# Kernel tuning notes

Measured on AMD Instinct MI355X. Metric: run time of the kernel, lower is better.

Reference implementation:

```python
import math
import jax, jax.numpy as jnp
from jax import lax

D_MODEL = 1024
BATCH = 16
SEQ = 2048
DEPTH = 4

GRID_W = 64
CTX_LEN = 256
N_MIXERS = 3
N_MOD = 9
D_FF = 2816
MACARON_W = 0.5
NORM_EPS = 1e-6
NEG_INF = -1e9

DA_HEADS = 8
DA_HEAD_DIM = 64
DA_Q_BLOCK = 128
ROPE_BASE = 10000.0
ROPE_PAIRS = DA_HEAD_DIM // 4

NA_HEADS = 16
NA_HEAD_DIM = D_MODEL // NA_HEADS
NA_ROWS = 8
NA_COLS = 16

RW_HEAD = 64
RW_HEADS = D_MODEL // RW_HEAD
RW_DECAY_LORA = 64
RW_AAA_LORA = 64
RW_GATE_LORA = 160
RW_LN_EPS = 64e-5


def _rmsnorm(h, g):
    hf = h.astype(jnp.float32)
    hf = hf * lax.rsqrt(jnp.mean(hf * hf, axis=-1, keepdims=True) + NORM_EPS)
    return hf.astype(h.dtype) * g


def _modulate(h, shift, scale):
    return h * (1 + scale) + shift


def _ffn_sublayer(h, mod, g_pre, g_post, w_in, w_out):
    shift, scale, gate = mod
    u = _modulate(_rmsnorm(h, g_pre), shift, scale)
    a, b = jnp.split(u @ w_in, 2, axis=-1)
    y = (jax.nn.silu(a) * b) @ w_out
    return h + MACARON_W * gate * _rmsnorm(y, g_post)


def _axial_rope_tables(seq_len):
    t = jnp.arange(seq_len)
    pos = jnp.stack([t // GRID_W, t % GRID_W], axis=-1).astype(jnp.float32)
    freq = ROPE_BASE ** (-jnp.arange(ROPE_PAIRS, dtype=jnp.float32) / ROPE_PAIRS)
    ang = pos[:, :, None] * freq
    return jnp.cos(ang), jnp.sin(ang)


def _axial_rope(x, cos, sin):
    d = x.shape[-1]
    xr = x.reshape(x.shape[:-1] + (2, 2, d // 4))
    x1, x2 = xr[..., 0, :], xr[..., 1, :]
    bshape = (cos.shape[0],) + (1,) * (x.ndim - 3) + (2, d // 4)
    c = cos.reshape(bshape).astype(x.dtype)
    s = sin.reshape(bshape).astype(x.dtype)
    return jnp.stack([x1 * c - x2 * s, x2 * c + x1 * s], axis=-2).reshape(x.shape)


def _attend(q, k, v):
    s = jnp.einsum('bthd,bkhd->bhtk', q, k).astype(jnp.float32)
    p = jax.nn.softmax(s, axis=-1).astype(v.dtype)
    return jnp.einsum('bhtk,bkhd->bthd', p, v)


def _diff_attend(q, k, v, lam):
    s = jnp.einsum('bthjd,bkhjd->bhjtk', q, k).astype(jnp.float32)
    p = jax.nn.softmax(s, axis=-1)
    p = p[:, :, 0] - lam.astype(jnp.float32) * p[:, :, 1]
    return jnp.einsum('bhtk,bkhe->bthe', p.astype(v.dtype), v)


def _diff_attention(uc, ux, w_in, w_out, lam_vec, subln_g, lam_init, cos, sin, need_ctx):
    B, S, D = ux.shape
    H, d = DA_HEADS, DA_HEAD_DIM

    def proj(u):
        L = u.shape[1]
        q, k, v = jnp.split(u @ w_in, 3, axis=-1)
        return (q.reshape(B, L, H, 2, d) * d ** -0.5, k.reshape(B, L, H, 2, d), v.reshape(B, L, H, 2 * d))

    qc, kc, vc = proj(uc)
    qx, kx, vx = proj(ux)
    qx = _axial_rope(qx, cos, sin)
    kx = _axial_rope(kx, cos, sin)
    lam = (jnp.exp(jnp.sum(lam_vec[0] * lam_vec[1])) - jnp.exp(jnp.sum(lam_vec[2] * lam_vec[3]))
           + lam_init)
    k_all = jnp.concatenate([kc, kx], axis=1)
    v_all = jnp.concatenate([vc, vx], axis=1)
    nb = S // DA_Q_BLOCK
    qb = jnp.moveaxis(qx.reshape(B, nb, DA_Q_BLOCK, H, 2, d), 1, 0)
    ox = lax.map(lambda q: _diff_attend(q, k_all, v_all, lam), qb)
    ox = jnp.moveaxis(ox, 0, 1).reshape(B, S, H, 2 * d)

    def out(o):
        o = _rmsnorm(o, subln_g) * (1 - lam_init)
        return o.reshape(o.shape[0], o.shape[1], H * 2 * d) @ w_out

    yx = out(ox)
    yc = out(_diff_attend(qc, kc, vc, lam)) if need_ctx else None
    return yc, yx


def _neighbourhood_attention(uc, ux, w_in, w_out, rpb, need_ctx):
    B, S, D = ux.shape
    C = uc.shape[1]
    H, d = NA_HEADS, NA_HEAD_DIM
    rows = S // GRID_W
    kr = min(NA_ROWS, rows)

    def proj(u):
        L = u.shape[1]
        q, k, v = jnp.split(u @ w_in, 3, axis=-1)
        return q.reshape(B, L, H, d) * d ** -0.5, k.reshape(B, L, H, d), v.reshape(B, L, H, d)

    qc, kc, vc = proj(uc)
    qx, kx, vx = proj(ux)
    q_grid = qx.reshape(B, rows, GRID_W, H, d)
    k_grid = kx.reshape(B, rows, GRID_W, H, d)
    v_grid = vx.reshape(B, rows, GRID_W, H, d)
    col = jnp.arange(GRID_W)
    col_start = jnp.clip(col - NA_COLS // 2, 0, GRID_W - NA_COLS)
    col_in = (col[None, :] >= col_start[:, None]) & (col[None, :] < col_start[:, None] + NA_COLS)
    col_off = jnp.clip(col[None, :] - col[:, None] + NA_COLS - 1, 0, 2 * NA_COLS - 2)
    col_bias = jnp.where(col_in, rpb[:, :, col_off].astype(jnp.float32), NEG_INF)

    def row_block(r):
        rs = jnp.clip(r - kr // 2, 0, rows - kr)
        q = lax.dynamic_index_in_dim(q_grid, r, axis=1, keepdims=False)
        kb = lax.dynamic_slice_in_dim(k_grid, rs, kr, axis=1)
        vb = lax.dynamic_slice_in_dim(v_grid, rs, kr, axis=1)
        bias = jnp.swapaxes(col_bias[:, rs + jnp.arange(kr) - r + NA_ROWS - 1], 1, 2)
        s_lat = jnp.einsum('bqhd,brkhd->bhqrk', q, kb).astype(jnp.float32) + bias
        s_ctx = jnp.einsum('bqhd,bchd->bhqc', q, kc).astype(jnp.float32)
        s = jnp.concatenate([s_ctx, s_lat.reshape(B, H, GRID_W, kr * GRID_W)], axis=-1)
        p = jax.nn.softmax(s, axis=-1).astype(vx.dtype)
        p_ctx = p[..., :C]
        p_lat = p[..., C:].reshape(B, H, GRID_W, kr, GRID_W)
        return (jnp.einsum('bhqc,bchd->bqhd', p_ctx, vc)
                + jnp.einsum('bhqrk,brkhd->bqhd', p_lat, vb))

    ox = lax.map(row_block, jnp.arange(rows))
    yx = jnp.moveaxis(ox, 0, 1).reshape(B, S, D) @ w_out
    yc = _attend(qc, kc, vc).reshape(B, C, D) @ w_out if need_ctx else None
    return yc, yx


def _rwkv7_prep(u, mu, w_in, w0, w1, w2, a0, a1, a2, g1, g2, k_k, k_a):
    B, L, D = u.shape
    H, N = RW_HEADS, RW_HEAD
    f32 = jnp.float32
    zero = jnp.zeros_like(u[:, :1])
    xx = 0.5 * (jnp.concatenate([zero, u[:, :-1]], axis=1) + jnp.concatenate([u[:, 1:], zero], axis=1)) - u
    xr, xw, xk, xv, xa, xg = [u + xx * mu[j] for j in range(6)]
    w_r, w_k, w_v = jnp.split(w_in, 3, axis=1)
    r = xr @ w_r
    k = xk @ w_k
    v = xv @ w_v
    lora_w = jnp.einsum('zblr,zrd->zbld', jnp.tanh(jnp.einsum('bld,zdr->zblr', xw, w1)), w2)
    w_log = -jax.nn.softplus(-(w0[:, None, None, :] + lora_w).astype(f32)) - 0.5
    decay = jnp.exp(-jnp.exp(w_log))
    a = jax.nn.sigmoid(a0[:, None, None, :]
                       + jnp.einsum('zblr,zrd->zbld', jnp.einsum('bld,zdr->zblr', xa, a1), a2))
    g = jax.nn.sigmoid(xg @ g1) @ g2
    kk = (k * k_k).reshape(B, L, H, N).astype(f32)
    kk = kk / jnp.maximum(jnp.linalg.norm(kk, axis=-1, keepdims=True), 1e-12)
    kd = k[None] * (1 + (a - 1) * k_a)

    def heads(t):
        return t.reshape(t.shape[:-1] + (H, N)).astype(f32)

    def two(t):
        return jnp.broadcast_to(t, (2,) + t.shape)

    def orient(t):
        t = jnp.stack([t[0], jnp.flip(t[1], axis=1)])
        return jnp.moveaxis(t, 2, 0)

    scan_in = (orient(two(heads(r))), orient(heads(decay)), orient(heads(kd)),
               orient(two(heads(v))), orient(two(-kk)), orient(kk[None] * heads(a)))
    return scan_in, (r, kd, v, g)


def _wkv7_scan(state0, r, w, k, v, a, b):
    def step(S, inp):
        rt, wt, kt, vt, at, bt = inp
        sa = jnp.einsum('zbhvk,zbhk->zbhv', S, at)
        S = S * wt[..., None, :] + sa[..., :, None] * bt[..., None, :] + vt[..., :, None] * kt[..., None, :]
        return S, jnp.einsum('zbhvk,zbhk->zbhv', S, rt)
    return lax.scan(step, state0, (r, w, k, v, a, b))


def _rwkv7_readout(y, r, kd, v, g, r_k, ln_g, ln_b, w_out):
    B, L, D = r.shape
    H, N = RW_HEADS, RW_HEAD
    y = jnp.moveaxis(y, 0, 2)
    y = y[0] + jnp.flip(y[1], axis=1)
    mean = jnp.mean(y, axis=-1, keepdims=True)
    var = jnp.mean(jnp.square(y - mean), axis=-1, keepdims=True)
    y = ((y - mean) * lax.rsqrt(var + RW_LN_EPS)).reshape(B, L, D).astype(r.dtype) * ln_g + ln_b
    rh = r.reshape(B, L, H, N)
    kh = (kd[0] + kd[1]).reshape(B, L, H, N)
    bonus = jnp.sum(rh * kh * r_k, axis=-1, keepdims=True) * v.reshape(B, L, H, N)
    return ((y + bonus.reshape(B, L, D)) * g) @ w_out


def _rwkv7_mixer(uc, ux, mu, w_in, w_out, w0, w1, w2, a0, a1, a2, g1, g2, k_k, k_a, r_k,
                 ln_g, ln_b, need_ctx):
    B = ux.shape[0]
    in_c, aux_c = _rwkv7_prep(uc, mu, w_in, w0, w1, w2, a0, a1, a2, g1, g2, k_k, k_a)
    in_x, aux_x = _rwkv7_prep(ux, mu, w_in, w0, w1, w2, a0, a1, a2, g1, g2, k_k, k_a)
    s0 = jnp.zeros((2, B, RW_HEADS, RW_HEAD, RW_HEAD), jnp.float32)
    s_ctx, y_c = _wkv7_scan(s0, *in_c)
    _, y_x = _wkv7_scan(s_ctx, *in_x)
    yx = _rwkv7_readout(y_x, *aux_x, r_k, ln_g, ln_b, w_out)
    yc = _rwkv7_readout(y_c, *aux_c, r_k, ln_g, ln_b, w_out) if need_ctx else None
    return yc, yx


def setup_inputs(seed: int = 0) -> dict:
    key = jax.random.key(seed)
    ks = iter(jax.random.split(key, 48))
    f32 = jnp.float32
    D, F = D_MODEL, D_FF
    n_a, n_b, n_c = [len(range(m, DEPTH, N_MIXERS)) for m in range(N_MIXERS)]

    def nrm(shape, scale):
        return jax.random.normal(next(ks), shape, f32) * scale

    def gain(shape):
        return 1.0 + nrm(shape, 0.05)

    return {
        'x': nrm((BATCH, SEQ, D), 1.0),
        'c': nrm((BATCH, D), 1.0),
        'ctx': nrm((BATCH, CTX_LEN, D), 1.0),
        'c_ctx': nrm((D,), 1.0),
        'ada_w': nrm((DEPTH, D, N_MOD * D), 0.5 * D ** -0.5),
        'ada_b': nrm((DEPTH, N_MOD * D), 0.02),
        'norm_g': gain((DEPTH, 6, D)),
        'ffn_w_in': nrm((DEPTH, 2, D, 2 * F), D ** -0.5),
        'ffn_w_out': nrm((DEPTH, 2, F, D), F ** -0.5),
        'da_w_in': nrm((n_a, D, 3 * D), D ** -0.5),
        'da_w_out': nrm((n_a, D, D), D ** -0.5),
        'da_lambda': nrm((n_a, 4, DA_HEAD_DIM), 0.1),
        'da_subln_g': gain((n_a, 2 * DA_HEAD_DIM)),
        'na_w_in': nrm((n_b, D, 3 * D), D ** -0.5),
        'na_w_out': nrm((n_b, D, D), D ** -0.5),
        'na_rpb': nrm((n_b, NA_HEADS, 2 * NA_ROWS - 1, 2 * NA_COLS - 1), 0.2),
        'rw_mu': jax.random.uniform(next(ks), (n_c, 6, D), f32),
        'rw_w_in': nrm((n_c, D, 3 * D), D ** -0.5),
        'rw_w_out': nrm((n_c, D, D), D ** -0.5),
        'rw_w0': jax.random.uniform(next(ks), (n_c, 2, D), f32, -6.0, -1.0),
        'rw_w1': nrm((n_c, 2, D, RW_DECAY_LORA), D ** -0.5),
        'rw_w2': nrm((n_c, 2, RW_DECAY_LORA, D), 0.1 * RW_DECAY_LORA ** -0.5),
# ... rest of the reference not shown
```

## Files before the change

### kernel.hip

```cpp
#include <hip/hip_runtime.h>
#include <hip/hip_cooperative_groups.h>
#include <cstdio>
#include <cstdint>
namespace cg = cooperative_groups;
#ifndef REP_MASK
#define REP_MASK 0
#endif

#define LAS __attribute__((address_space(3)))
#define DI __device__ __forceinline__
typedef unsigned short bf16_t;
typedef short bf16x8 __attribute__((ext_vector_type(8)));
typedef short s16x4 __attribute__((ext_vector_type(4)));
typedef float f32x2 __attribute__((ext_vector_type(2)));
typedef float f32x4 __attribute__((ext_vector_type(4)));
typedef float f32x16 __attribute__((ext_vector_type(16)));
typedef unsigned u32x4 __attribute__((ext_vector_type(4)));
typedef unsigned u32x2 __attribute__((ext_vector_type(2)));
typedef __bf16 bf2_t __attribute__((ext_vector_type(2)));

constexpr int DM = 1024, NB = 16, SEQ = 2048, CTX = 256, LROW = 2304, MROWS = NB * LROW, FF = 2816, NMOD = 9216;
constexpr float NORM_EPS = 1e-6f;
constexpr float LOG2E = 1.4426950408889634f;
constexpr float QSCALE = 0.125f * LOG2E;
// ... 374 lines not shown
            float ss = 0.f;
#pragma unroll
            for (int j = 0; j < 4; ++j) ss += (h[j].x * h[j].x + h[j].y * h[j].y) + (h[j].z * h[j].z + h[j].w * h[j].w);
            const float rstd = 1.f / sqrtf(wave_sum(ss) * (1.f / DM) + NORM_EPS);
            bf16_t* ur = P.U + (size_t)row * P.ldu + l4;
#pragma unroll
            for (int j = 0; j < 4; ++j) { const f32x4 u = ((h[j] * rstd) * gpr[j]) * scl[j] + shf[j];
                *(u32x2*)(ur + 256 * j) = (u32x2){pk2(u.x, u.y), pk2(u.z, u.w)}; }
        }
    }
#undef RP_ADDR
#undef RP_LOAD
}

DI void xx_pass(Frame& F, unsigned char* ws) {
    bf16_t* U = (bf16_t*)(ws + WS_U);
    for (int row = F.gw; row < MROWS; row += F.NGW) {
        const int t = row % LROW;
        const bool first = (t == 0) || (t == CTX), lastr = (t == CTX - 1) || (t == LROW - 1);
        const bf16_t* ur = U + (size_t)row * 2048 + 8 * F.lane;
#pragma unroll
        for (int j = 0; j < 2; ++j) {
            const u32x4 c = *(const u32x4*)(ur + 512 * j);
            u32x4 p = {0u, 0u, 0u, 0u}, n = {0u, 0u, 0u, 0u};
            if (!first) p = *(const u32x4*)(ur - 2048 + 512 * j);
            if (!lastr) n = *(const u32x4*)(ur + 2048 + 512 * j);
            u32x4 o;
#pragma unroll
            for (int e = 0; e < 4; ++e) { const float lo = 0.5f * (bflo(p[e]) + bflo(n[e])) - bflo(c[e]); const float hi = 0.5f * (bfhi(p[e]) + bfhi(n[e])) - bfhi(c[e]); o[e] = pk2(lo, hi); }
            *(u32x4*)((bf16_t*)ur + 1024 + 512 * j) = o;
        }
    }
}

DI f32x16 mfma32(bf16x8 a, bf16x8 b, f32x16 c) { return __builtin_amdgcn_mfma_f32_32x32x16_bf16(a, b, c, 0, 0, 0); }
DI bf16x8 pack8(const f32x16& x, int s) { u32x4 p; p.x = pk2(x[8 * s], x[8 * s + 1]); p.y = pk2(x[8 * s + 2], x[8 * s + 3]); p.z = pk2(x[8 * s + 4], x[8 * s + 5]); p.w = pk2(x[8 * s + 6], x[8 * s + 7]); return __builtin_bit_cast(bf16x8, p); }
typedef short v4i16_t __attribute__((ext_vector_type(4)));
DI s16x4 vtr(LAS const unsigned char* p) { return __builtin_bit_cast(s16x4, __builtin_amdgcn_ds_read_tr16_b64_v4i16((LAS v4i16_t*)p)); }
DI float max3f(float a, float b, float c) { return __builtin_fmaxf(__builtin_fmaxf(a, b), c); }
DI float max16(const f32x16& p) { float a = max3f(p[0], p[1], p[2]), b = max3f(p[3], p[4], p[5]);
    a = max3f(a, p[6], p[7]); b = max3f(b, p[8], p[9]); a = max3f(a, p[10], p[11]); b = max3f(b, p[12], p[13]); a = max3f(a, p[14], p[15]); return __builtin_fmaxf(a, b); }

template <int NDB>
DI void softmax_pv(f32x16& p0, f32x16& p1, f32x16 (&o)[NDB], f32x16& negm, float& m_run, float& l_run, const bool first, LAS float* wsf, LAS const unsigned char* Vb, int KP, int r, int hh, int lane) {
    float mx = __builtin_fmaxf(max16(p0), max16(p1)); mx = __builtin_fmaxf(mx, __shfl_xor(mx, 32));
    if (first || __any(mx > 8.f)) {
        const float delta = first ? mx : __builtin_fmaxf(mx, 0.f);
        m_run += delta;
#pragma unroll
        for (int i = 0; i < 16; ++i) { p0[i] -= delta; p1[i] -= delta; negm[i] = -m_run; }
        if (!first) {
            const float alpha = __builtin_amdgcn_exp2f(-delta);
            l_run *= alpha;
            if (hh == 0) wsf[r] = alpha;
#pragma unroll
            for (int g4 = 0; g4 < 4; ++g4) { const f32x4 a4 = *(const LAS f32x4*)(wsf + 8 * g4 + 4 * hh);
#pragma unroll
                for (int d = 0; d < NDB; ++d)
#pragma unroll
                    for (int e = 0; e < 4; ++e) o[d][4 * g4 + e] *= a4[e]; }
        }
    }
    f32x2 ls2 = {0.f, 0.f};
#pragma unroll
    for (int i = 0; i < 16; i += 2) {
        p0[i] = __builtin_amdgcn_exp2f(p0[i]); p0[i + 1] = __builtin_amdgcn_exp2f(p0[i + 1]); p1[i] = __builtin_amdgcn_exp2f(p1[i]); p1[i + 1] = __builtin_amdgcn_exp2f(p1[i + 1]);
        ls2 += (f32x2){p0[i], p0[i + 1]}; ls2 += (f32x2){p1[i], p1[i + 1]};
    }
    l_run += ls2.x + ls2.y;
    const int i16 = lane & 15, q4 = i16 >> 2, p4 = i16 & 3, g1 = (lane >> 4) & 1;
    LAS const unsigned char* vl = Vb + (4 * hh + q4) * 64 + 32 * g1 + 8 * p4;
    const bf16x8 pa[4] = {pack8(p0, 0), pack8(p0, 1), pack8(p1, 0), pack8(p1, 1)};
    s16x4 flo[2][NDB], fhi[2][NDB];
#pragma unroll
    for (int d = 0; d < NDB; ++d) { flo[0][d] = vtr(vl + d * 4096); fhi[0][d] = vtr(vl + 8 * 64 + d * 4096); }
#pragma unroll
    for (int k = 0; k < 4; ++k) {
        if (k + 1 < 4) {
            LAS const unsigned char* vk = vl + 16 * (k + 1) * 64;
#pragma unroll
            for (int d = 0; d < NDB; ++d) { flo[(k + 1) & 1][d] = vtr(vk + d * 4096); fhi[(k + 1) & 1][d] = vtr(vk + 8 * 64 + d * 4096); }
        }
        __builtin_amdgcn_sched_barrier(0);
        __builtin_amdgcn_s_setprio(1);
#pragma unroll
        for (int d = 0; d < NDB; ++d) { const bf16x8 vb = __builtin_shufflevector(flo[k & 1][d], fhi[k & 1][d], 0, 1, 2, 3, 4, 5, 6, 7); o[d] = mfma32(pa[k], vb, o[d]); }
        __builtin_amdgcn_s_setprio(0);
        __builtin_amdgcn_sched_barrier(0);
    }
}

DI void da_unit(LAS unsigned char* lds, const int tid, const bf16_t* QKV, bf16_t* O, int q_row0, int kv_row0, int NT, int h, float lam, float one_m_li, const float* subg) {
    const int lane = tid & 63, wid = __builtin_amdgcn_readfirstlane(tid >> 6), r = lane & 31, hh = lane >> 5;
    const int qg = wid >> 1, j = wid & 1;
    constexpr int KP = 272, STG = 2 * 64 * KP;
    LAS float* wsf = (LAS float*)(lds + 2 * STG) + wid * 64;
    const bf16_t* gbase = QKV + (size_t)(kv_row0 + (tid >> 4)) * 3072 + 1024 + h * 128 + (tid & 15) * 8;
    const int lbase = (tid >> 4) * KP + (tid & 15) * 16;
    const int vbase = ((tid & 15) >> 2) * 4096 + (tid >> 4) * 64 + (tid & 3) * 16;
    u32x4 st[4];
#define DA_LOAD(t) do { _Pragma("unroll") for (int i = 0; i < 4; ++i) st[i] = *(const u32x4*)(gbase + (size_t)(t) * 64 * 3072 + (size_t)(i & 1) * 32 * 3072 + (i >> 1) * 1024); } while (0)
#define DA_STORE(buf) do { _Pragma("unroll") for (int i = 0; i < 2; ++i) { *(LAS u32x4*)(lds + (buf) * STG + lbase + i * 32 * KP) = st[i]; *(LAS u32x4*)(lds + (buf) * STG + 64 * KP + vbase + i * 32 * 64) = st[2 + i]; } } while (0)
    const bf16_t* qp = QKV + (size_t)(q_row0 + 32 * qg + r) * 3072 + h * 128 + j * 64 + 8 * hh;
    bf16x8 qr[4];
#pragma unroll
    for (int d0 = 0; d0 < 4; ++d0) qr[d0] = *(const bf16x8*)(qp + 16 * d0);
    f32x16 o[4];
#pragma unroll
    for (int d = 0; d < 4; ++d)
#pragma unroll
        for (int i = 0; i < 16; ++i) o[d][i] = 0.f;
    float m_run = 0.f, l_run = 0.f;
    f32x16 negm;
#pragma unroll
    for (int i = 0; i < 16; ++i) negm[i] = 0.f;
    DA_LOAD(0); DA_STORE(0); __syncthreads();
    for (int t = 0; t < NT; ++t) {
        const int cur = t & 1;
        if (t + 1 < NT) DA_LOAD(t + 1);
        LAS const unsigned char* Kb = lds + cur * STG + j * 128 + r * KP + hh * 16;
        LAS const unsigned char* Vb = lds + cur * STG + 64 * KP;
        f32x16 p0 = negm, p1 = negm;
        __builtin_amdgcn_s_setprio(1);
#pragma unroll
        for (int d0 = 0; d0 < 4; ++d0) { const bf16x8 k0 = *(const LAS bf16x8*)(Kb + d0 * 32), k1 = *(const LAS bf16x8*)(Kb + 32 * KP + d0 * 32);
            p0 = mfma32(k0, qr[d0], p0); p1 = mfma32(k1, qr[d0], p1); }
        __builtin_amdgcn_s_setprio(0);
        softmax_pv<4>(p0, p1, o, negm, m_run, l_run, t == 0, wsf, Vb, KP, r, hh, lane);
        if (t + 1 < NT) DA_STORE(cur ^ 1);
        LDS_BARRIER();
    }
#undef DA_LOAD
#undef DA_STORE
    const float lt = l_run + __shfl_xor(l_run, 32);
    if (hh == 0) wsf[r] = 1.f / lt;
    float rl[16];
#pragma unroll
    for (int g4 = 0; g4 < 4; ++g4) { const f32x4 a4 = *(const LAS f32x4*)(wsf + 8 * g4 + 4 * hh);
#pragma unroll
        for (int e = 0; e < 4; ++e) rl[4 * g4 + e] = a4[e]; }
    LAS float* R = (LAS float*)lds + qg * 32 * 132;
    if (j == 1) {
#pragma unroll
        for (int d = 0; d < 4; ++d)
#pragma unroll
            for (int i = 0; i < 16; ++i) R[((i & 3) + 8 * (i >> 2) + 4 * hh) * 132 + d * 32 + r] = o[d][i] * rl[i] * lam;
    }
    __syncthreads();
    if (j == 0) {
#pragma unroll
        for (int d = 0; d < 4; ++d)
#pragma unroll
            for (int i = 0; i < 16; ++i) { const int idx = ((i & 3) + 8 * (i >> 2) + 4 * hh) * 132 + d * 32 + r; R[idx] = o[d][i] * rl[i] - R[idx]; }
    }
    __syncthreads();
    {
        const int row = tid >> 2, qtr = tid & 3;
        LAS const float* rp = (LAS const float*)lds + (row >> 5) * 32 * 132 + (row & 31) * 132 + qtr * 32;
        f32x4 v[8]; float ss = 0.f;
#pragma unroll
        for (int c = 0; c < 8; ++c) { v[c] = *(const LAS f32x4*)(rp + 4 * c); ss += (v[c].x * v[c].x + v[c].y * v[c].y) + (v[c].z * v[c].z + v[c].w * v[c].w); }
        ss += __shfl_xor(ss, 1); ss += __shfl_xor(ss, 2);
        const float rs = one_m_li / sqrtf(ss * (1.f / 128.f) + NORM_EPS);
        bf16_t* op = O + (size_t)(q_row0 + row) * DM + h * 128 + qtr * 32;
        const float* gp = subg + qtr * 32;
#pragma unroll
        for (int c = 0; c < 4; ++c) { const f32x4 g0 = *(const f32x4*)(gp + 8 * c), g1 = *(const f32x4*)(gp + 8 * c + 4); const f32x4 a = v[2 * c] * rs * g0, b = v[2 * c + 1] * rs * g1;
            *(u32x4*)(op + 8 * c) = (u32x4){pk2(a.x, a.y), pk2(a.z, a.w), pk2(b.x, b.y), pk2(b.z, b.w)}; }
    }
    __syncthreads();
}

DI void da_phase(Frame& F, unsigned char* ws, int l) {
    const bf16_t* QKV = (const bf16_t*)(ws + WS_ACT); bf16_t* O = (bf16_t*)(ws + WS_U);
    const int slot = l / 3; const bool last = (l == 3);
    const float* lamv = (const float*)(ws + WS_LAM); const float lam = lamv[2 * slot], li = lamv[2 * slot + 1];
    const float* subg = F.in[I_DASUB] + slot * 128;
    const int nunits = 2048 + (last ? 0 : 256);
    for (int u = F.vcu; u < nunits; u += F.G) {
        if (u < 2048) { const int bh = u >> 4, qt = u & 15, b = bh >> 3, h = bh & 7;
            da_unit(F.lds, F.tid, QKV, O, b * LROW + CTX + qt * 128, b * LROW, 36, h, lam, 1.f - li, subg); }
        else { const int v = u - 2048, bh = v >> 1, qt = v & 1, b = bh >> 3, h = bh & 7;
            da_unit(F.lds, F.tid, QKV, O, b * LROW + qt * 128, b * LROW, 4, h, lam, 1.f - li, subg); }
    }
}

DI void na_unit(LAS unsigned char* lds, const int tid, const bf16_t* QKV, bf16_t* O, const float* rpb, int b, int h, int R, int ctxq) {
    const int lane = tid & 63, wid = __builtin_amdgcn_readfirstlane(tid >> 6), r = lane & 31, hh = lane >> 5;
    constexpr int KP = 144, STG = 2 * 64 * KP;
    LAS float* wsf = (LAS float*)(lds + 2 * STG) + wid * 64;
    LAS float* rpbL = (LAS float*)(lds + 2 * STG + 2048);
    const int rw = 4 * R + (wid >> 1), cq = 32 * (wid & 1) + r;
    const int rs_w = min(max(rw - 4, 0), 24);
    const int rlo = min(max(4 * R - 4, 0), 24), rhi = min(max(4 * R - 1, 0), 24) + 7;
    const int NT = ctxq ? 4 : 4 + (rhi - rlo + 1);
    const int q_row = ctxq ? b * LROW + 32 * wid + r : b * LROW + CTX + R * 256 + 32 * wid + r;
    if (!ctxq) for (int i = tid; i < 465; i += 512) rpbL[i] = rpb[h * 465 + i] * LOG2E;
    const int srow = tid >> 3, sch = tid & 7;
    const bf16_t* gb = QKV + (size_t)(b * LROW) * 3072 + 1024 + h * 64 + sch * 8;
    const int lbase = srow * KP + sch * 16;
    u32x4 st[2];
#define NA_ROW(t) ((t) < 4 ? 64 * (t) : CTX + (rlo + (t) - 4) * 64)
#define NA_LOAD(t) do { const bf16_t* _g = gb + (size_t)(NA_ROW(t) + srow) * 3072; st[0] = *(const u32x4*)_g; st[1] = *(const u32x4*)(_g + 1024); } while (0)
#define NA_STORE(buf) do { *(LAS u32x4*)(lds + (buf) * STG + lbase) = st[0]; *(LAS u32x4*)(lds + (buf) * STG + 64 * KP + (sch >> 2) * 4096 + srow * 64 + (sch & 3) * 16) = st[1]; } while (0)
    const bf16_t* qp = QKV + (size_t)q_row * 3072 + h * 64 + 8 * hh;
    bf16x8 qr[4];
#pragma unroll
    for (int d0 = 0; d0 < 4; ++d0) qr[d0] = *(const bf16x8*)(qp + 16 * d0);
    f32x16 o[2];
#pragma unroll
    for (int d = 0; d < 2; ++d)
#pragma unroll
        for (int i = 0; i < 16; ++i) o[d][i] = 0.f;
    float m_run = 0.f, l_run = 0.f;
    f32x16 negm;
#pragma unroll
    for (int i = 0; i < 16; ++i) negm[i] = 0.f;
    const int cs = min(max(cq - 8, 0), 48);
    NA_LOAD(0); NA_STORE(0); __syncthreads();
    for (int t = 0; t < NT; ++t) {
        const int cur = t & 1;
        if (t + 1 < NT) NA_LOAD(t + 1);
        const int ri = rlo + t - 4;
        const bool active = (t < 4) || (ri >= rs_w && ri <= rs_w + 7);
        if (active) {
            LAS const unsigned char* Kb = lds + cur * STG + r * KP + hh * 16;
            LAS const unsigned char* Vb = lds + cur * STG + 64 * KP;
            f32x16 p0 = negm, p1 = negm;
#pragma unroll
            for (int d0 = 0; d0 < 4; ++d0) { const bf16x8 k0 = *(const LAS bf16x8*)(Kb + d0 * 32), k1 = *(const LAS bf16x8*)(Kb + 32 * KP + d0 * 32);
                p0 = mfma32(k0, qr[d0], p0); p1 = mfma32(k1, qr[d0], p1); }
            if (t >= 4) {
                LAS const float* bt = rpbL + (ri - rw + 7) * 31 + 15 - cq;
#pragma unroll
                for (int i = 0; i < 16; ++i) { const int ck = (i & 3) + 8 * (i >> 2) + 4 * hh;
                    { const bool in = (ck >= cs) && (ck < cs + 16); const float bv = bt[in ? ck : cq]; p0[i] = in ? p0[i] + bv : -1e30f; }
                    { const int ck2 = ck + 32; const bool in = (ck2 >= cs) && (ck2 < cs + 16); const float bv = bt[in ? ck2 : cq]; p1[i] = in ? p1[i] + bv : -1e30f; } }
            }
            softmax_pv<2>(p0, p1, o, negm, m_run, l_run, t == 0, wsf, Vb, KP, r, hh, lane);
        }
        if (t + 1 < NT) NA_STORE(cur ^ 1);
        LDS_BARRIER();
    }
#undef NA_ROW
#undef NA_LOAD
#undef NA_STORE
    const float lt = l_run + __shfl_xor(l_run, 32);
    if (hh == 0) wsf[r] = 1.f / lt;
    const int orow0 = (ctxq ? b * LROW : b * LROW + CTX + R * 256) + 32 * wid;
#pragma unroll
    for (int g4 = 0; g4 < 4; ++g4) { const f32x4 a4 = *(const LAS f32x4*)(wsf + 8 * g4 + 4 * hh);
#pragma unroll
        for (int e = 0; e < 4; ++e) { const int i = 4 * g4 + e; const int q = 8 * g4 + 4 * hh + e;
            bf16_t* op = O + (size_t)(orow0 + q) * DM + h * 64 + r;
            op[0] = (bf16_t)(pk2(o[0][i] * a4[e], 0.f) & 0xffffu); op[32] = (bf16_t)(pk2(o[1][i] * a4[e], 0.f) & 0xffffu); } }
    __syncthreads();
}

DI void na_phase(Frame& F, unsigned char* ws) {
    const bf16_t* QKV = (const bf16_t*)(ws + WS_ACT); bf16_t* O = (bf16_t*)(ws + WS_U);
    for (int u = F.vcu; u < 2048 + 256; u += F.G) {
        if (u < 2048) { const int bh = u >> 3, R = u & 7; na_unit(F.lds, F.tid, QKV, O, F.in[I_NARPB], bh >> 4, bh & 15, R, 0); }
        else { const int bh = u - 2048; na_unit(F.lds, F.tid, QKV, O, F.in[I_NARPB], bh >> 4, bh & 15, 0, 1); }
    }
}

template <int CTRL> DI float dppf(float x) { return __int_as_float(__builtin_amdgcn_update_dpp(0, __float_as_int(x), CTRL, 0xf, 0xf, false)); }
DI float allred8(float x) {
    float a, b, c;
    asm volatile("s_nop 1\n\tv_add_f32_dpp %0, %1, %1 row_half_mirror row_mask:0xf bank_mask:0xf bound_ctrl:1" : "=v"(a) : "v"(x));
    asm volatile("s_nop 1\n\tv_add_f32_dpp %0, %1, %1 quad_perm:[1,0,3,2] row_mask:0xf bank_mask:0xf bound_ctrl:1" : "=v"(b) : "v"(a));
    asm volatile("s_nop 1\n\tv_add_f32_dpp %0, %1, %1 quad_perm:[2,3,0,1] row_mask:0xf bank_mask:0xf bound_ctrl:1" : "=v"(c) : "v"(b));
    return c;
}
DI float allred8_ref(float x) { x += dppf<0x141>(x); x += dppf<0xB1>(x); x += dppf<0x4E>(x); return x; }
DI float allred16(float x) { x += dppf<0x128>(x); x += dppf<0x124>(x); x += dppf<0x122>(x); x += dppf<0x121>(x); return x; }
DI void rwkv_scan(Frame& F, unsigned char* ws) {
    const bf16_t* X = (const bf16_t*)(ws + WS_ACT);
    bf16_t* Y0 = (bf16_t*)(ws + WS_U) + (size_t)MROWS * DM;
    bf16_t* Y1 = (bf16_t*)(ws + WS_Y);
    float* CD = (float*)(ws + WS_CD);
    const int tid = F.tid, lane = F.lane, g = tid >> 8, gt = tid & 255, gwv = (tid >> 6) & 3;
    LAS float* buf = (LAS float*)(F.lds) + g * 6144;
    LAS float* ybuf = (LAS float*)(F.lds + 49152) + g * 8192;
    LAS float* red = (LAS float*)(F.lds + 114688) + g * 128;
    for (int s0 = F.vcu * 2; s0 < 512; s0 += F.G * 2) {
        const int s = s0 + g, dir = s >> 8, b = (s >> 4) & 15, h = s & 15;
        const int ch = 16 * gwv + (lane & 15), chn = h * 64 + ch, rq = lane >> 4;
        bf16x8 bw[2], ba[2];
#pragma unroll
        for (int ks = 0; ks < 2; ++ks) { u32x4 pw, pa;
#pragma unroll
            for (int e = 0; e < 4; ++e) { const int k = 32 * ks + 8 * rq + 2 * e;
                pw[e] = pk2(F.in[I_RWW2][(size_t)(dir * 64 + k) * 1024 + chn], F.in[I_RWW2][(size_t)(dir * 64 + k + 1) * 1024 + chn]);
                pa[e] = pk2(F.in[I_RWA2][(size_t)(dir * 64 + k) * 1024 + chn], F.in[I_RWA2][(size_t)(dir * 64 + k + 1) * 1024 + chn]); }
            bw[ks] = __builtin_bit_cast(bf16x8, pw); ba[ks] = __builtin_bit_cast(bf16x8, pa); }
        const float w0c = F.in[I_RWW0][dir * 1024 + chn], a0c = F.in[I_RWA0][dir * 1024 + chn], kkc = F.in[I_RWKK][chn], kac = F.in[I_RWKA][chn], rkc = F.in[I_RWRK][chn];
        const bf16_t* Xb = X + (size_t)(b * LROW) * 3584;
        bf16_t* Yd = (dir ? Y1 : Y0) + (size_t)(b * LROW) * DM + h * 64;
        float* CDd = CD + ((size_t)dir * MROWS + (size_t)b * LROW) * 16 + h;
        f32x2 S2[8];
#pragma unroll
        for (int i = 0; i < 8; ++i) S2[i] = (f32x2){0.f, 0.f};
        const int kgrp = lane & 7, vpair = lane >> 3;
        bf16x8 ahw[2], aha[2]; bf16_t rr_[4], kr_[4], vr_[4];
#define SC_RLO(c) (dir ? (((c) < 16 ? 255 - 16 * (c) : 2559 - 16 * (c)) - 15) : 16 * (c))
#define SC_LOAD(c) do { const int _rlo = SC_RLO(c); const bf16_t* _p = Xb + (size_t)(_rlo + (lane & 15)) * 3584 + 3072 + dir * 64 + 8 * rq; \
        ahw[0] = *(const bf16x8*)_p; ahw[1] = *(const bf16x8*)(_p + 32); aha[0] = *(const bf16x8*)(_p + 128); aha[1] = *(const bf16x8*)(_p + 160); \
        _Pragma("unroll") for (int j = 0; j < 4; ++j) { const bf16_t* _q = Xb + (size_t)(_rlo + 4 * rq + j) * 3584 + chn; rr_[j] = _q[0]; kr_[j] = _q[1024]; vr_[j] = _q[2048]; } } while (0)
        SC_LOAD(0);
        for (int c = 0; c < 144; ++c) {
            const int rlo = SC_RLO(c);
            LAS float* cb = buf;
            f32x4 accw = {0.f, 0.f, 0.f, 0.f}, acca = {0.f, 0.f, 0.f, 0.f};
#pragma unroll
            for (int ks = 0; ks < 2; ++ks) { accw = __builtin_amdgcn_mfma_f32_16x16x32_bf16(ahw[ks], bw[ks], accw, 0, 0, 0); acca = __builtin_amdgcn_mfma_f32_16x16x32_bf16(aha[ks], ba[ks], acca, 0, 0, 0); }
            float dec[4], av[4], kkv[4], kd[4], rv[4], vv[4];
#pragma unroll
            for (int j = 0; j < 4; ++j) {
                const float z = w0c + accw[j]; dec[j] = fast_exp(-0.6065306597126334f * sigmoidf_(z));
                av[j] = sigmoidf_(a0c + acca[j]);
                const float kx = bf2f(kr_[j]); rv[j] = bf2f(rr_[j]); vv[j] = bf2f(vr_[j]);
                kkv[j] = kx * kkc; kd[j] = kx * (1.f + (av[j] - 1.f) * kac);
                const float nsq = allred16(kkv[j] * kkv[j]), cp = allred16(rv[j] * kd[j] * rkc);
                if ((lane & 15) == 0) { red[(4 * rq + j) * 4 + gwv] = nsq; red[64 + (4 * rq + j) * 4 + gwv] = cp; }
            }
            LDS_BARRIER();
#pragma unroll
            for (int j = 0; j < 4; ++j) {
                const int rr = 4 * rq + j, js = dir ? 15 - rr : rr;
                const f32x4 n4 = *(const LAS f32x4*)(red + rr * 4);
                const float inv = __builtin_amdgcn_rsqf(fmaxf((n4.x + n4.y) + (n4.z + n4.w), 1e-24f));
                const float kkn = kkv[j] * inv;
                LAS float* d = cb + js * 384 + ch;
                d[0] = rv[j]; d[64] = dec[j]; d[128] = kd[j]; d[192] = -kkn; d[256] = kkn * av[j]; d[320] = vv[j];
            }
            if (gt < 16) { const f32x4 c4 = *(const LAS f32x4*)(red + 64 + gt * 4); CDd[(size_t)(rlo + gt) * 16] = (c4.x + c4.y) + (c4.z + c4.w); }
            if (c + 1 < 144) SC_LOAD(c + 1);
            LDS_BARRIER();
#pragma unroll 2
            for (int js = 0; js < 16; ++js) {
                LAS const float* sb = cb + js * 384 + 8 * kgrp;
                const f32x4 r0 = *(const LAS f32x4*)(sb), r1 = *(const LAS f32x4*)(sb + 4);
                const f32x4 w0 = *(const LAS f32x4*)(sb + 64), w1 = *(const LAS f32x4*)(sb + 68);
                const f32x4 d0 = *(const LAS f32x4*)(sb + 128), d1 = *(const LAS f32x4*)(sb + 132);
                const f32x4 a0 = *(const LAS f32x4*)(sb + 192), a1 = *(const LAS f32x4*)(sb + 196);
                const f32x4 b0 = *(const LAS f32x4*)(sb + 256), b1 = *(const LAS f32x4*)(sb + 260);
                const f32x2 vt = *(const LAS f32x2*)(cb + js * 384 + 320 + 16 * gwv + 2 * vpair);
                const float rr8[8] = {r0.x, r0.y, r0.z, r0.w, r1.x, r1.y, r1.z, r1.w};
                const float ww8[8] = {w0.x, w0.y, w0.z, w0.w, w1.x, w1.y, w1.z, w1.w};
                const float dd8[8] = {d0.x, d0.y, d0.z, d0.w, d1.x, d1.y, d1.z, d1.w};
                const float aa8[8] = {a0.x, a0.y, a0.z, a0.w, a1.x, a1.y, a1.z, a1.w};
                const float bb8[8] = {b0.x, b0.y, b0.z, b0.w, b1.x, b1.y, b1.z, b1.w};
                f32x2 sA = S2[0] * aa8[0], sB = S2[1] * aa8[1];
#pragma unroll
                for (int q = 2; q < 8; q += 2) { sA += S2[q] * aa8[q]; sB += S2[q + 1] * aa8[q + 1]; }
                f32x2 sa = sA + sB; sa.x = allred8(sa.x); sa.y = allred8(sa.y);
                f32x2 yA = {0.f, 0.f}, yB = {0.f, 0.f};
#pragma unroll
                for (int q = 0; q < 8; q += 2) {
                    S2[q]     = S2[q]     * ww8[q]     + (sa * bb8[q]     + vt * dd8[q]);
                    S2[q + 1] = S2[q + 1] * ww8[q + 1] + (sa * bb8[q + 1] + vt * dd8[q + 1]);
                    yA += S2[q] * rr8[q]; yB += S2[q + 1] * rr8[q + 1];
                }
                const f32x2 y = yA + yB;
                LAS float* yp = ybuf + js * 512 + (16 * gwv + 2 * vpair) * 8 + kgrp;
                yp[0] = y.x; yp[8] = y.y;
            }
            LDS_BARRIER();
            { const int rr = gt >> 4, c4 = (gt & 15) * 4, js = dir ? 15 - rr : rr;
              f32x4 yv;
#pragma unroll
              for (int e = 0; e < 4; ++e) { const f32x4 q0 = *(const LAS f32x4*)(ybuf + js * 512 + (c4 + e) * 8), q1 = *(const LAS f32x4*)(ybuf + js * 512 + (c4 + e) * 8 + 4);
                  yv[e] = ((q0.x + q0.y) + (q0.z + q0.w)) + ((q1.x + q1.y) + (q1.z + q1.w)); }
              *(u32x2*)(Yd + (size_t)(rlo + rr) * DM + c4) = (u32x2){pk2(yv.x, yv.y), pk2(yv.z, yv.w)}; }
        }
#undef SC_RLO
#undef SC_LOAD
        __syncthreads();
    }
}

DI void rwkv_readout(Frame& F, unsigned char* ws) {
    const bf16_t* X = (const bf16_t*)(ws + WS_ACT);
    bf16_t* G = (bf16_t*)(ws + WS_U);
    const bf16_t* Y0 = G + (size_t)MROWS * DM; const bf16_t* Y1 = (const bf16_t*)(ws + WS_Y);
    const float* CD = (const float*)(ws + WS_CD);
    const int c0 = 16 * F.lane, hd = F.lane >> 2;
    for (int row = F.gw; row < MROWS; row += F.NGW) {
        float y[16], vv[16], gg[16];
#pragma unroll
        for (int j = 0; j < 2; ++j) {
            const u32x4 a = *(const u32x4*)(Y0 + (size_t)row * DM + c0 + 8 * j), bq = *(const u32x4*)(Y1 + (size_t)row * DM + c0 + 8 * j);
            const u32x4 v4 = *(const u32x4*)(X + (size_t)row * 3584 + 2048 + c0 + 8 * j), g4 = *(const u32x4*)(G + (size_t)row * DM + c0 + 8 * j);
#pragma unroll
            for (int e = 0; e < 4; ++e) { y[8 * j + 2 * e] = bflo(a[e]) + bflo(bq[e]); y[8 * j + 2 * e + 1] = bfhi(a[e]) + bfhi(bq[e]);
                vv[8 * j + 2 * e] = bflo(v4[e]); vv[8 * j + 2 * e + 1] = bfhi(v4[e]); gg[8 * j + 2 * e] = bflo(g4[e]); gg[8 * j + 2 * e + 1] = bfhi(g4[e]); }
        }
        float s = 0.f;
#pragma unroll
        for (int i = 0; i < 16; ++i) s += y[i];
        s += __shfl_xor(s, 1); s += __shfl_xor(s, 2);
        const float mean = s * (1.f / 64.f); float q = 0.f;
#pragma unroll
        for (int i = 0; i < 16; ++i) { y[i] -= mean; q += y[i] * y[i]; }
        q += __shfl_xor(q, 1); q += __shfl_xor(q, 2);
        const float rstd = 1.f / sqrtf(q * (1.f / 64.f) + 64e-5f);
        const float cc = CD[(size_t)row * 16 + hd] + CD[((size_t)MROWS + row) * 16 + hd];
        u32x4 o[2];
#pragma unroll
        for (int j = 0; j < 2; ++j)
#pragma unroll
            for (int e = 0; e < 4; ++e) { const int i = 8 * j + 2 * e;
                const float z0 = ((y[i] * rstd) * F.in[I_RWLNG][c0 + i] + F.in[I_RWLNB][c0 + i] + cc * vv[i]) * gg[i];
                const float z1 = ((y[i + 1] * rstd) * F.in[I_RWLNG][c0 + i + 1] + F.in[I_RWLNB][c0 + i + 1] + cc * vv[i + 1]) * gg[i + 1];
                o[j][e] = pk2(z0, z1); }
        *(u32x4*)(G + (size_t)row * DM + c0) = o[0]; *(u32x4*)(G + (size_t)row * DM + c0 + 8) = o[1];
    }
}


#define XB_TMO      128
#define XB_XCNT(j)  (256  + 64 * (j))
#define XB_XSUB(j)  (1280 + 64 * (j))
#define XB_XGEN(j)  (2304 + 64 * (j))
#define XB_TOP      3328
#define XB_TOPGEN   3392
#define XCD_BAR_WORDS 3456
#define XB_SPIN_CAP (1u << 18)
DI unsigned xb_ld(unsigned* p)              { return __hip_atomic_load(p, __ATOMIC_RELAXED, __HIP_MEMORY_SCOPE_AGENT); }
DI unsigned xb_add(unsigned* p, unsigned v) { return __hip_atomic_fetch_add(p, v, __ATOMIC_RELAXED, __HIP_MEMORY_SCOPE_AGENT); }
DI unsigned xb_xcc_id() { return (unsigned)__builtin_amdgcn_s_getreg((3 << 11) | 20) & 0xFu; }
#define XB_SPIN(cond, bar) do { unsigned _sp = 0; while (cond) { __builtin_amdgcn_s_sleep(1); \
    if ((++_sp & 255u) == 0u) { if (xb_ld(&(bar)[XB_TMO])) break; if (_sp > XB_SPIN_CAP) { atomicAdd(&(bar)[XB_TMO], 1u); break; } } } } while (0)
struct XcdBarrier { unsigned* bar; unsigned x; volatile LAS unsigned* st; };
DI XcdBarrier xcd_barrier_post(unsigned* bar, volatile LAS unsigned* st) {
    XcdBarrier b; b.bar = bar; b.x = xb_xcc_id(); b.st = st;
    if (threadIdx.x == 0) (void)xb_add(&bar[XB_XCNT(b.x)], 1u);
    return b;
}
DI void xcd_barrier_complete(unsigned* bar, unsigned x, unsigned& nloc, unsigned& nx) {
    const unsigned G = gridDim.x * gridDim.y * gridDim.z;
    unsigned sum, cnt, mine, sp = 0u;
    for (;;) {
        sum = 0u; cnt = 0u; mine = 0u;
#pragma unroll
        for (unsigned j = 0; j < 16; ++j) { const unsigned c = xb_ld(&bar[XB_XCNT(j)]); sum += c; cnt += (c > 0u) ? 1u : 0u; mine = (j == x) ? c : mine; }
        if (sum == G) break;
        __builtin_amdgcn_s_sleep(1);
        if ((++sp & 255u) == 0u) { if (xb_ld(&bar[XB_TMO])) break; if (sp > XB_SPIN_CAP) { atomicAdd(&bar[XB_TMO], 1u); break; } }
    }
    nloc = mine > 0u ? mine : 1u; nx = cnt > 0u ? cnt : 1u;
}
DI void xcd_barrier(const XcdBarrier& b) {
    asm volatile("s_waitcnt vmcnt(0)" ::: "memory");
    __syncthreads();
    if (threadIdx.x == 0) {
// ... 151 lines not shown
```

Baseline: 10.31 ms.

## Move RWKV scan state reductions onto MFMA and drop attention setprio

The RWKV-7 scan inner loop now computes the state-times-a reduction and the state-times-r readout with 16x16x32 bf16 MFMAs instead of per-lane FMAs followed by DPP all-reductions and an LDS cross-lane sum. It stores the a and r operands in bf16, repacks the fp32 state into bf16 B-operands every step, software-pipelines the per-step operand loads, and shrinks the LDS staging and y buffers. Separately, it removes the s_setprio bumps around the attention MFMA blocks. The risk is that the recurrent reductions now read a bf16-rounded copy of the state and operands, which may lose accuracy across the 2048-step scan.

```diff
diff --git a/kernel.hip b/kernel.hip
--- a/kernel.hip
+++ b/kernel.hip
@@ -480,10 +480,8 @@
             for (int d = 0; d < NDB; ++d) { flo[(k + 1) & 1][d] = vtr(vk + d * 4096); fhi[(k + 1) & 1][d] = vtr(vk + 8 * 64 + d * 4096); }
         }
         __builtin_amdgcn_sched_barrier(0);
-        __builtin_amdgcn_s_setprio(1);
 #pragma unroll
         for (int d = 0; d < NDB; ++d) { const bf16x8 vb = __builtin_shufflevector(flo[k & 1][d], fhi[k & 1][d], 0, 1, 2, 3, 4, 5, 6, 7); o[d] = mfma32(pa[k], vb, o[d]); }
-        __builtin_amdgcn_s_setprio(0);
         __builtin_amdgcn_sched_barrier(0);
     }
 }
@@ -519,11 +517,9 @@
         LAS const unsigned char* Kb = lds + cur * STG + j * 128 + r * KP + hh * 16;
         LAS const unsigned char* Vb = lds + cur * STG + 64 * KP;
         f32x16 p0 = negm, p1 = negm;
-        __builtin_amdgcn_s_setprio(1);
 #pragma unroll
         for (int d0 = 0; d0 < 4; ++d0) { const bf16x8 k0 = *(const LAS bf16x8*)(Kb + d0 * 32), k1 = *(const LAS bf16x8*)(Kb + 32 * KP + d0 * 32);
             p0 = mfma32(k0, qr[d0], p0); p1 = mfma32(k1, qr[d0], p1); }
-        __builtin_amdgcn_s_setprio(0);
         softmax_pv<4>(p0, p1, o, negm, m_run, l_run, t == 0, wsf, Vb, KP, r, hh, lane);
         if (t + 1 < NT) DA_STORE(cur ^ 1);
         LDS_BARRIER();
@@ -679,9 +675,9 @@
     bf16_t* Y1 = (bf16_t*)(ws + WS_Y);
     float* CD = (float*)(ws + WS_CD);
     const int tid = F.tid, lane = F.lane, g = tid >> 8, gt = tid & 255, gwv = (tid >> 6) & 3;
-    LAS float* buf = (LAS float*)(F.lds) + g * 6144;
-    LAS float* ybuf = (LAS float*)(F.lds + 49152) + g * 8192;
-    LAS float* red = (LAS float*)(F.lds + 114688) + g * 128;
+    LAS float* buf = (LAS float*)(F.lds) + g * 5120;
+    LAS float* ybuf = (LAS float*)(F.lds + 40960) + g * 1024;
+    LAS float* red = (LAS float*)(F.lds + 49152) + g * 128;
     for (int s0 = F.vcu * 2; s0 < 512; s0 += F.G * 2) {
         const int s = s0 + g, dir = s >> 8, b = (s >> 4) & 15, h = s & 15;
         const int ch = 16 * gwv + (lane & 15), chn = h * 64 + ch, rq = lane >> 4;
@@ -700,7 +696,9 @@
         f32x2 S2[8];
 #pragma unroll
         for (int i = 0; i < 8; ++i) S2[i] = (f32x2){0.f, 0.f};
-        const int kgrp = lane & 7, vpair = lane >> 3;
+        bf16x8 Bs[2];
+        Bs[0] = (bf16x8){0, 0, 0, 0, 0, 0, 0, 0}; Bs[1] = Bs[0];
+        const int vl = lane & 15, kq = lane >> 4;
         bf16x8 ahw[2], aha[2]; bf16_t rr_[4], kr_[4], vr_[4];
 #define SC_RLO(c) (dir ? (((c) < 16 ? 255 - 16 * (c) : 2559 - 16 * (c)) - 15) : 16 * (c))
 #define SC_LOAD(c) do { const int _rlo = SC_RLO(c); const bf16_t* _p = Xb + (size_t)(_rlo + (lane & 15)) * 3584 + 3072 + dir * 64 + 8 * rq; \
@@ -724,53 +722,60 @@
                 if ((lane & 15) == 0) { red[(4 * rq + j) * 4 + gwv] = nsq; red[64 + (4 * rq + j) * 4 + gwv] = cp; }
             }
             LDS_BARRIER();
+            const bf16_t rr_s[4] = {rr_[0], rr_[1], rr_[2], rr_[3]};
 #pragma unroll
             for (int j = 0; j < 4; ++j) {
                 const int rr = 4 * rq + j, js = dir ? 15 - rr : rr;
                 const f32x4 n4 = *(const LAS f32x4*)(red + rr * 4);
                 const float inv = __builtin_amdgcn_rsqf(fmaxf((n4.x + n4.y) + (n4.z + n4.w), 1e-24f));
                 const float kkn = kkv[j] * inv;
-                LAS float* d = cb + js * 384 + ch;
-                d[0] = rv[j]; d[64] = dec[j]; d[128] = kd[j]; d[192] = -kkn; d[256] = kkn * av[j]; d[320] = vv[j];
+                LAS float* d = cb + js * 320 + ch;
+                d[0] = dec[j]; d[64] = kkn * av[j]; d[128] = kd[j]; d[192] = vv[j];
+                LAS bf16_t* db = (LAS bf16_t*)(cb + js * 320 + 256) + ch;
+                db[0] = (bf16_t)(pk2(-kkn, 0.f) & 0xffffu); db[64] = rr_s[j];
             }
             if (gt < 16) { const f32x4 c4 = *(const LAS f32x4*)(red + 64 + gt * 4); CDd[(size_t)(rlo + gt) * 16] = (c4.x + c4.y) + (c4.z + c4.w); }
             if (c + 1 < 144) SC_LOAD(c + 1);
             LDS_BARRIER();
-#pragma unroll 2
+            bf16x8 oa[2][2], orr[2][2]; f32x4 ow[2][4]; float ovt[2];
+#define SC_OPS(P, js_) do { LAS const float* sb_ = cb + (js_) * 320; LAS const bf16_t* ab_ = (LAS const bf16_t*)(sb_ + 256) + 8 * kq; \
+                oa[P][0] = *(const LAS bf16x8*)(ab_); oa[P][1] = *(const LAS bf16x8*)(ab_ + 32); orr[P][0] = *(const LAS bf16x8*)(ab_ + 64); orr[P][1] = *(const LAS bf16x8*)(ab_ + 96); \
+                _Pragma("unroll") for (int s_ = 0; s_ < 2; ++s_) { LAS const float* ob2_ = sb_ + 32 * s_ + 8 * kq; ow[P][2 * s_] = *(const LAS f32x4*)(ob2_); ow[P][2 * s_ + 1] = *(const LAS f32x4*)(ob2_ + 4); } \
+                ovt[P] = sb_[192 + 16 * gwv + vl]; } while (0)
+            SC_OPS(0, 0);
+#pragma unroll
             for (int js = 0; js < 16; ++js) {
-                LAS const float* sb = cb + js * 384 + 8 * kgrp;
-                const f32x4 r0 = *(const LAS f32x4*)(sb), r1 = *(const LAS f32x4*)(sb + 4);
-                const f32x4 w0 = *(const LAS f32x4*)(sb + 64), w1 = *(const LAS f32x4*)(sb + 68);
-                const f32x4 d0 = *(const LAS f32x4*)(sb + 128), d1 = *(const LAS f32x4*)(sb + 132);
-                const f32x4 a0 = *(const LAS f32x4*)(sb + 192), a1 = *(const LAS f32x4*)(sb + 196);
-                const f32x4 b0 = *(const LAS f32x4*)(sb + 256), b1 = *(const LAS f32x4*)(sb + 260);
-                const f32x2 vt = *(const LAS f32x2*)(cb + js * 384 + 320 + 16 * gwv + 2 * vpair);
-                const float rr8[8] = {r0.x, r0.y, r0.z, r0.w, r1.x, r1.y, r1.z, r1.w};
-                const float ww8[8] = {w0.x, w0.y, w0.z, w0.w, w1.x, w1.y, w1.z, w1.w};
-                const float dd8[8] = {d0.x, d0.y, d0.z, d0.w, d1.x, d1.y, d1.z, d1.w};
-                const float aa8[8] = {a0.x, a0.y, a0.z, a0.w, a1.x, a1.y, a1.z, a1.w};
-                const float bb8[8] = {b0.x, b0.y, b0.z, b0.w, b1.x, b1.y, b1.z, b1.w};
-                f32x2 sA = S2[0] * aa8[0], sB = S2[1] * aa8[1];
-#pragma unroll
-                for (int q = 2; q < 8; q += 2) { sA += S2[q] * aa8[q]; sB += S2[q + 1] * aa8[q + 1]; }
-                f32x2 sa = sA + sB; sa.x = allred8(sa.x); sa.y = allred8(sa.y);
-                f32x2 yA = {0.f, 0.f}, yB = {0.f, 0.f};
-#pragma unroll
-                for (int q = 0; q < 8; q += 2) {
-                    S2[q]     = S2[q]     * ww8[q]     + (sa * bb8[q]     + vt * dd8[q]);
-                    S2[q + 1] = S2[q + 1] * ww8[q + 1] + (sa * bb8[q + 1] + vt * dd8[q + 1]);
-                    yA += S2[q] * rr8[q]; yB += S2[q + 1] * rr8[q + 1];
+                const int P = js & 1;
+                f32x4 obv[4], odv[4];
+                { LAS const float* sb_ = cb + js * 320 + 8 * kq;
+#pragma unroll
+                  for (int s_ = 0; s_ < 2; ++s_) { obv[2 * s_] = *(const LAS f32x4*)(sb_ + 32 * s_ + 64); obv[2 * s_ + 1] = *(const LAS f32x4*)(sb_ + 32 * s_ + 68); odv[2 * s_] = *(const LAS f32x4*)(sb_ + 32 * s_ + 128); odv[2 * s_ + 1] = *(const LAS f32x4*)(sb_ + 32 * s_ + 132); } }
+                __builtin_amdgcn_sched_barrier(0);
+                if (js + 1 < 16) SC_OPS(P ^ 1, js + 1);
+                __builtin_amdgcn_sched_barrier(0);
+                f32x4 acs = {0.f, 0.f, 0.f, 0.f};
+                acs = __builtin_amdgcn_mfma_f32_16x16x32_bf16(oa[P][0], Bs[0], acs, 0, 0, 0); acs = __builtin_amdgcn_mfma_f32_16x16x32_bf16(oa[P][1], Bs[1], acs, 0, 0, 0);
+                const float vt = ovt[P];
+                const float sa = acs[0];
+#pragma unroll
+                for (int s_ = 0; s_ < 2; ++s_) {
+                    const f32x4 w0 = ow[P][2 * s_], w1 = ow[P][2 * s_ + 1], b0 = obv[2 * s_], b1 = obv[2 * s_ + 1], d0 = odv[2 * s_], d1 = odv[2 * s_ + 1];
+                    S2[4 * s_ + 0] = S2[4 * s_ + 0] * (f32x2){w0.x, w0.y} + ((f32x2){b0.x, b0.y} * sa + (f32x2){d0.x, d0.y} * vt);
+                    S2[4 * s_ + 1] = S2[4 * s_ + 1] * (f32x2){w0.z, w0.w} + ((f32x2){b0.z, b0.w} * sa + (f32x2){d0.z, d0.w} * vt);
+                    S2[4 * s_ + 2] = S2[4 * s_ + 2] * (f32x2){w1.x, w1.y} + ((f32x2){b1.x, b1.y} * sa + (f32x2){d1.x, d1.y} * vt);
+                    S2[4 * s_ + 3] = S2[4 * s_ + 3] * (f32x2){w1.z, w1.w} + ((f32x2){b1.z, b1.w} * sa + (f32x2){d1.z, d1.w} * vt);
+                    u32x4 pk; pk.x = pk2(S2[4 * s_ + 0].x, S2[4 * s_ + 0].y); pk.y = pk2(S2[4 * s_ + 1].x, S2[4 * s_ + 1].y); pk.z = pk2(S2[4 * s_ + 2].x, S2[4 * s_ + 2].y); pk.w = pk2(S2[4 * s_ + 3].x, S2[4 * s_ + 3].y);
+                    Bs[s_] = __builtin_bit_cast(bf16x8, pk);
                 }
-                const f32x2 y = yA + yB;
-                LAS float* yp = ybuf + js * 512 + (16 * gwv + 2 * vpair) * 8 + kgrp;
-                yp[0] = y.x; yp[8] = y.y;
+                f32x4 acy = {0.f, 0.f, 0.f, 0.f};
+                acy = __builtin_amdgcn_mfma_f32_16x16x32_bf16(orr[P][0], Bs[0], acy, 0, 0, 0); acy = __builtin_amdgcn_mfma_f32_16x16x32_bf16(orr[P][1], Bs[1], acy, 0, 0, 0);
+                if (kq == 0) ybuf[js * 64 + 16 * gwv + vl] = acy[0];
+                __builtin_amdgcn_sched_barrier(0);
             }
+#undef SC_OPS
             LDS_BARRIER();
             { const int rr = gt >> 4, c4 = (gt & 15) * 4, js = dir ? 15 - rr : rr;
-              f32x4 yv;
-#pragma unroll
-              for (int e = 0; e < 4; ++e) { const f32x4 q0 = *(const LAS f32x4*)(ybuf + js * 512 + (c4 + e) * 8), q1 = *(const LAS f32x4*)(ybuf + js * 512 + (c4 + e) * 8 + 4);
-                  yv[e] = ((q0.x + q0.y) + (q0.z + q0.w)) + ((q1.x + q1.y) + (q1.z + q1.w)); }
+              const f32x4 yv = *(const LAS f32x4*)(ybuf + js * 64 + c4);
               *(u32x2*)(Yd + (size_t)(rlo + rr) * DM + c4) = (u32x2){pk2(yv.x, yv.y), pk2(yv.z, yv.w)}; }
         }
 #undef SC_RLO
```

Result: no change. 10.17 ms (-1.4%).
